# Kernel optimization log

Measured on AMD Instinct MI355X. Metric: run time of the kernel, lower is better.

The kernel has to match this reference:

```python
import math
import jax, jax.numpy as jnp
from jax import lax

D_MODEL = 1024
BATCH = 8
SEQ = 2048
DEPTH = 4

GRID_W = 64
CTX_LEN = 256
EPS = 1e-6
D_RNN = 1024
LRU_BLOCKS = 16
LRU_BW = D_RNN // LRU_BLOCKS
CONV_W = 4
CONV_LEFT = 2
LRU_C = 8.0
ATTN_HEADS = 8
ATTN_DH = D_MODEL // (2 * ATTN_HEADS)
D_QK = ATTN_HEADS * 2 * ATTN_DH
D_V = ATTN_HEADS * 2 * ATTN_DH
Q_BLOCK = 128
ROPE_THETA = 10000.0
ROPE_FREQS = ATTN_DH // 4
PEER_HEADS = 8
N_KEYS = 128
N_EXPERTS = N_KEYS * N_KEYS
PEER_DQ = 128
PEER_TOPK = 16
PEER_CHUNK = 32
D_IN = 2 * D_RNN + 2 * D_QK + D_V + 2 * D_MODEL
SPLIT_AT = (D_RNN, 2 * D_RNN, 2 * D_RNN + D_QK, 2 * D_RNN + 2 * D_QK,
            2 * D_RNN + 2 * D_QK + D_V, 2 * D_RNN + 2 * D_QK + D_V + D_MODEL)


def rmsnorm(x, g):
    xf = x.astype(jnp.float32)
    y = xf * lax.rsqrt(jnp.mean(xf * xf, axis=-1, keepdims=True) + EPS)
    return (y * g.astype(jnp.float32)).astype(x.dtype)


def modulate(h, shift, scale):
    return h * (1.0 + scale) + shift


def dwconv_centred(x, w, b):
    L = x.shape[1]
    xp = jnp.pad(x, ((0, 0), (CONV_LEFT, CONV_W - 1 - CONV_LEFT), (0, 0)))
    y = b
    for k in range(CONV_W):
        y = y + xp[:, k:k + L] * w[k]
    return y


def block_diag_linear(x, w, b):
    B, L, _ = x.shape
    xb = x.reshape(B, L, LRU_BLOCKS, LRU_BW)
    return jnp.einsum('blni,nij->blnj', xb, w).reshape(B, L, D_RNN) + b


def rglru_scan(u, w, b, lam, h0, reverse):
    uf = u.astype(jnp.float32)
    rec = jax.nn.sigmoid(block_diag_linear(u, w[0], b[0]).astype(jnp.float32))
    inp = jax.nn.sigmoid(block_diag_linear(u, w[1], b[1]).astype(jnp.float32))
    log_a = -LRU_C * rec * jax.nn.softplus(-lam.astype(jnp.float32))
    a = jnp.exp(log_a)
    drive = jnp.sqrt(-jnp.expm1(2.0 * log_a)) * (inp * uf)
    edge = -1 if reverse else 0
    drive = drive.at[:, edge].add(a[:, edge] * h0)

    def combine(earlier, later):
        return (earlier[0] * later[0], later[0] * earlier[1] + later[1])

    _, h = lax.associative_scan(combine, (a, drive), reverse=reverse, axis=1)
    return h, (h[:, 0] if reverse else h[:, -1])


def axial_rope_tables(n_tokens):
    rows = n_tokens // GRID_W
    row, col = jnp.meshgrid(jnp.arange(rows), jnp.arange(GRID_W), indexing='ij')
    pos = jnp.stack([row.reshape(-1), col.reshape(-1)], axis=-1).astype(jnp.float32)
    inv = ROPE_THETA ** (-jnp.arange(ROPE_FREQS, dtype=jnp.float32) / ROPE_FREQS)
    ang = pos[:, :, None] * inv
    return jnp.cos(ang), jnp.sin(ang)


def apply_rope(x, cos, sin):
    B, L, H, M, _ = x.shape
    xr = x.astype(jnp.float32).reshape(B, L, H, M, 2, 2, ROPE_FREQS)
    x1, x2 = xr[..., 0, :], xr[..., 1, :]
    c = cos[None, :, None, None]
    s = sin[None, :, None, None]
    out = jnp.stack([x1 * c - x2 * s, x2 * c + x1 * s], axis=-2)
    return out.reshape(x.shape).astype(x.dtype)


def diff_attend(q, k, v, lam):
    B, Lq = q.shape[:2]
    nb = Lq // Q_BLOCK
    qb = q.reshape(B, nb, Q_BLOCK, ATTN_HEADS, 2, ATTN_DH).swapaxes(0, 1)
    vf = v.astype(jnp.float32)

    def one_block(qi):
        s = jnp.einsum('bqhmd,bkhmd->bhmqk', qi, k, preferred_element_type=jnp.float32)
        p = jax.nn.softmax(s, axis=-1)
        w = p[:, :, 0] - lam * p[:, :, 1]
        return jnp.einsum('bhqk,bkhe->bqhe', w, vf)

    o = lax.map(one_block, qb)
    return o.swapaxes(0, 1).reshape(B, Lq, ATTN_HEADS, 2 * ATTN_DH)


def mixer(hx, hc, w_in, conv_w, conv_b, lru_w, lru_b, lru_lam, diff_lam, subln_g,
          w_br_lru, w_br_attn, w_out, lambda_init, cos, sin, update_ctx):
    B, L, _ = hx.shape
    C = hc.shape[1]
    dt = hx.dtype
    ul, gl, ql, kl, vl, gal, gbl = jnp.split(hx @ w_in, SPLIT_AT, axis=-1)
    uc, gc, qc, kc, vc, gac, gbc = jnp.split(hc @ w_in, SPLIT_AT, axis=-1)

    uc = dwconv_centred(uc, conv_w, conv_b)
    ul = dwconv_centred(ul, conv_w, conv_b)
    h0 = jnp.zeros((B, D_RNN), jnp.float32)
    hsum_c = jnp.zeros((B, C, D_RNN), jnp.float32)
    hsum_l = jnp.zeros((B, L, D_RNN), jnp.float32)
    for d, rev in enumerate((False, True)):
        h_c, state_c = rglru_scan(uc, lru_w[d], lru_b[d], lru_lam[d], h0, rev)
        h_l, _ = rglru_scan(ul, lru_w[d], lru_b[d], lru_lam[d], state_c, rev)
        hsum_c = hsum_c + h_c
        hsum_l = hsum_l + h_l

    def lru_branch(hsum, gate):
        return (hsum * jax.nn.gelu(gate.astype(jnp.float32))).astype(dt) @ w_br_lru

    lp = diff_lam.astype(jnp.float32)
    lam = jnp.exp(jnp.sum(lp[0] * lp[1])) - jnp.exp(jnp.sum(lp[2] * lp[3])) + lambda_init
    scale = ATTN_DH ** -0.5
    ql = apply_rope(ql.reshape(B, L, ATTN_HEADS, 2, ATTN_DH), cos, sin) * scale
    kl = apply_rope(kl.reshape(B, L, ATTN_HEADS, 2, ATTN_DH), cos, sin)
    qc = qc.reshape(B, C, ATTN_HEADS, 2, ATTN_DH) * scale
    kc = kc.reshape(B, C, ATTN_HEADS, 2, ATTN_DH)
    vl = vl.reshape(B, L, ATTN_HEADS, 2 * ATTN_DH)
    vc = vc.reshape(B, C, ATTN_HEADS, 2 * ATTN_DH)

    def attn_branch(q, k, v):
        o = rmsnorm(diff_attend(q, k, v, lam), subln_g) * (1.0 - lambda_init)
        return o.reshape(q.shape[0], q.shape[1], D_V).astype(dt) @ w_br_attn

    ya_l = attn_branch(ql, jnp.concatenate([kc, kl], axis=1), jnp.concatenate([vc, vl], axis=1))
    out_l = (jax.nn.sigmoid(gal) * lru_branch(hsum_l, gl) + jax.nn.sigmoid(gbl) * ya_l) @ w_out
    out_c = None
    if update_ctx:
        ya_c = attn_branch(qc, kc, vc)
        out_c = (jax.nn.sigmoid(gac) * lru_branch(hsum_c, gc) + jax.nn.sigmoid(gbc) * ya_c) @ w_out
    return out_l, out_c


def peer_ffn(h, wq, keys, u_tab, v_tab):
    B, L, D = h.shape
    q = (h @ wq).reshape(B, L, PEER_HEADS, 2, PEER_DQ // 2).astype(jnp.float32)
    s = jnp.einsum('blhpd,hpnd->blhpn', q, keys.astype(jnp.float32))
    v_top, i_top = lax.top_k(s, PEER_TOPK)
    cand = v_top[..., 0, :, None] + v_top[..., 1, None, :]
    best, pos = lax.top_k(cand.reshape(B, L, PEER_HEADS, PEER_TOPK * PEER_TOPK), PEER_TOPK)
    i1 = jnp.take_along_axis(i_top[..., 0, :], pos // PEER_TOPK, axis=-1)
    i2 = jnp.take_along_axis(i_top[..., 1, :], pos % PEER_TOPK, axis=-1)
    idx = i1 * N_KEYS + i2
    g = jax.nn.softmax(best, axis=-1)
    nc = L // PEER_CHUNK

    def chunk(a):
        return a.reshape((B, nc, PEER_CHUNK) + a.shape[2:]).swapaxes(0, 1)

    def body(args):
        hc, ic, gc = args
        act = jax.nn.gelu(jnp.einsum('btd,bthkd->bthk', hc, u_tab[ic]).astype(jnp.float32))
        return jnp.einsum('bthk,bthkd->btd', (act * gc).astype(h.dtype), v_tab[ic])

    y = lax.map(body, (chunk(h), chunk(idx), chunk(g)))
    return y.swapaxes(0, 1).reshape(B, L, D)


def setup_inputs(seed: int = 0) -> dict:
    key = jax.random.key(seed)
    ks = jax.random.split(key, 24)

    def nrm(k, shape, s):
        return jax.random.normal(k, shape, jnp.float32) * s

    D = D_MODEL
    u = jax.random.uniform(ks[13], (DEPTH, 2, D_RNN), jnp.float32, minval=0.9, maxval=0.999)
    a = u ** (1.0 / LRU_C)
    return {
        'x': nrm(ks[0], (BATCH, SEQ, D), 1.0),
        'c': nrm(ks[1], (BATCH, D), 1.0),
        'ctx': nrm(ks[2], (BATCH, CTX_LEN, D), 1.0),
        'c_ctx': nrm(ks[3], (D,), 1.0),
        'mod_w': nrm(ks[4], (DEPTH, D, 6 * D), 0.5 * D ** -0.5),
        'mod_b': nrm(ks[5], (DEPTH, 6 * D), 0.01),
        'norm1_g': 1.0 + nrm(ks[6], (DEPTH, D), 0.01),
        'norm2_g': 1.0 + nrm(ks[7], (DEPTH, D), 0.01),
        'w_in': nrm(ks[8], (DEPTH, D, D_IN), D ** -0.5),
        'conv_w': nrm(ks[9], (DEPTH, CONV_W, D_RNN), CONV_W ** -0.5),
        'conv_b': nrm(ks[10], (DEPTH, D_RNN), 0.01),
        'lru_w': nrm(ks[11], (DEPTH, 2, 2, LRU_BLOCKS, LRU_BW, LRU_BW), LRU_BW ** -0.5),
        'lru_b': nrm(ks[12], (DEPTH, 2, 2, D_RNN), 0.01),
        'lru_lam': jnp.log(a) - jnp.log1p(-a),
        'diff_lam': nrm(ks[14], (DEPTH, 4, ATTN_DH), 0.1),
        'subln_g': 1.0 + nrm(ks[15], (DEPTH, 2 * ATTN_DH), 0.01),
        'w_br_lru': nrm(ks[16], (DEPTH, D_RNN, D), D_RNN ** -0.5),
        'w_br_attn': nrm(ks[17], (DEPTH, D_V, D), D_V ** -0.5),
        'w_out': nrm(ks[18], (DEPTH, D, D), D ** -0.5),
        'peer_wq': nrm(ks[19], (DEPTH, D, PEER_HEADS * PEER_DQ), D ** -0.5),
        'peer_keys': nrm(ks[20], (DEPTH, PEER_HEADS, 2, N_KEYS, PEER_DQ // 2), (PEER_DQ // 2) ** -0.5),
        'peer_u': nrm(ks[21], (DEPTH, N_EXPERTS, D), D ** -0.5),
        'peer_v': nrm(ks[22], (DEPTH, N_EXPERTS, D), PEER_HEADS ** -0.5),
        'final_g': 1.0 + nrm(ks[23], (D,), 0.01),
    }


def reference(x, c, ctx, c_ctx, mod_w, mod_b, norm1_g, norm2_g, w_in, conv_w, conv_b,
              lru_w, lru_b, lru_lam, diff_lam, subln_g, w_br_lru, w_br_attn, w_out,
              peer_wq, peer_keys, peer_u, peer_v, final_g):
    L = x.shape[1]
    cos, sin = axial_rope_tables(L)
    s_lat = jax.nn.silu(c)
    s_ctx = jax.nn.silu(c_ctx)
    for li in range(DEPTH):
        update_ctx = li < DEPTH - 1
        lambda_init = 0.8 - 0.6 * math.exp(-0.3 * li)
        m_l = jnp.split((s_lat @ mod_w[li] + mod_b[li])[:, None, :], 6, axis=-1)
        m_c = jnp.split(s_ctx @ mod_w[li] + mod_b[li], 6, axis=-1)
        hx = modulate(rmsnorm(x, norm1_g[li]), m_l[0], m_l[1])
        hc = modulate(rmsnorm(ctx, norm1_g[li]), m_c[0], m_c[1])
        out_l, out_c = mixer(hx, hc, w_in[li], conv_w[li], conv_b[li], lru_w[li], lru_b[li],
                             lru_lam[li], diff_lam[li], subln_g[li], w_br_lru[li], w_br_attn[li],
                             w_out[li], lambda_init, cos, sin, update_ctx)
        x = x + m_l[2] * out_l
        x = x + m_l[5] * peer_ffn(modulate(rmsnorm(x, norm2_g[li]), m_l[3], m_l[4]),
                                  peer_wq[li], peer_keys[li], peer_u[li], peer_v[li])
        if update_ctx:
            ctx = ctx + m_c[2] * out_c
            ctx = ctx + m_c[5] * peer_ffn(modulate(rmsnorm(ctx, norm2_g[li]), m_c[3], m_c[4]),
                                          peer_wq[li], peer_keys[li], peer_u[li], peer_v[li])
    return rmsnorm(x, final_g)
```

## Files before the change

kernel.hip:

```cpp
#include <hip/hip_runtime.h>
#include <cstdio>
#include <cstdint>

#ifndef PROBE_CAT
#define PROBE_CAT 0
#endif
#ifndef PROBE_N
#define PROBE_N 1
#endif
#define PEER_DBG_SIMPLE_REDUCE 0
#define PEER_DBG_NAIVE_EPI 0
#ifndef OPT_LRU
#define OPT_LRU 1
#endif
constexpr int D = 1024, NBATCH = 8, SEQ = 2048, CTXL = 256, DEPTH = 4;
constexpr int ML = NBATCH * SEQ, MC = NBATCH * CTXL, MT = ML + MC;
constexpr int DIN = 7168;
constexpr int C_U = 0, C_GL = 1024, C_Q = 2048, C_K = 3072, C_V = 4096, C_GA = 5120, C_GB = 6144;
constexpr float EPS = 1e-6f;
constexpr int NTHREADS = 512, NWAVES = 8;

typedef unsigned short bf16_t;
__device__ __forceinline__ float bf2f(bf16_t v) { return __uint_as_float(((unsigned)v) << 16); }
__device__ __forceinline__ unsigned pk2(float lo, float hi) { unsigned r; asm("v_cvt_pk_bf16_f32 %0, %1, %2" : "=v"(r) : "v"(lo), "v"(hi)); return r; }
// ... 92 lines not shown
    bf16_t* O; int ldc; const float* bias; int split_cols; size_t split_stride; float scale0;
    __device__ __forceinline__ void operator()(const f32x4 (&acc)[2][2][4][2], const Unit& u, int wr, int wc, int fr, int fq) const {
        const int row0 = u.pm * BM + wr * 64 + fr; int colt = u.pn * BM; bf16_t* base = O;
        float sc = 1.f; if (split_cols) { const int t = colt / split_cols; base += (size_t)t * split_stride; colt -= t * split_cols; if (t == 0) sc = scale0; }
        const int col0 = colt + wc * 32 + 8 * fq, bcol0 = u.pn * BM + wc * 32 + 8 * fq;
        f32x4 bv[2][2];
#pragma unroll
        for (int bj = 0; bj < 2; ++bj)
#pragma unroll
            for (int n = 0; n < 2; ++n) bv[bj][n] = bias ? *(const f32x4*)(bias + bcol0 + bj * HALF + 4 * n) : (f32x4){0.f, 0.f, 0.f, 0.f};
#pragma unroll
        for (int ai = 0; ai < 2; ++ai)
#pragma unroll
            for (int m = 0; m < 4; ++m) { bf16_t* rowp = base + (size_t)(row0 + ai * HALF + m * 16) * ldc + col0;
#pragma unroll
                for (int bj = 0; bj < 2; ++bj) { f32x4 v0 = acc[ai][bj][m][0] + bv[bj][0], v1 = acc[ai][bj][m][1] + bv[bj][1];
                    if (ACT == 1) { f32x2 a = gelu_pk((f32x2){v0[0], v0[1]}), b = gelu_pk((f32x2){v0[2], v0[3]}), c = gelu_pk((f32x2){v1[0], v1[1]}), d = gelu_pk((f32x2){v1[2], v1[3]});
                        v0 = (f32x4){a.x, a.y, b.x, b.y}; v1 = (f32x4){c.x, c.y, d.x, d.y}; }
                    v0 = v0 * sc; v1 = v1 * sc; u32x4 w; w.x = cvt_pk_bf16(v0[0], v0[1]); w.y = cvt_pk_bf16(v0[2], v0[3]); w.z = cvt_pk_bf16(v1[0], v1[1]); w.w = cvt_pk_bf16(v1[2], v1[3]);
                    *(u32x4*)(rowp + bj * HALF) = w; } }
    }
};
__device__ __forceinline__ float bflo(unsigned w) { return __uint_as_float(w << 16); }
__device__ __forceinline__ float bfhi(unsigned w) { return __uint_as_float(w & 0xffff0000u); }
__device__ __forceinline__ float sigm(float x) { return 1.f / (1.f + __expf(-x)); }

struct EpiIn {
    static constexpr bool PERM = true, AFTER_DRAIN = false;
    bf16_t* O; const float* rope;
    __device__ __forceinline__ void operator()(const f32x4 (&acc)[2][2][4][2], const Unit& u, int wr, int wc, int fr, int fq) const {
        const int row0 = u.pm * BM + wr * 64 + fr, col0 = u.pn * BM + wc * 32 + 8 * fq;
        const bool dorope = (u.pn >= 8) && (u.pn < 16) && (u.pm < 64);
        const int i0 = ((wc & 1) << 4) + 4 * fq;
#pragma unroll
        for (int ai = 0; ai < 2; ++ai)
#pragma unroll
            for (int m = 0; m < 4; ++m) { const int row = row0 + ai * HALF + m * 16; bf16_t* rowp = O + (size_t)row * DIN + col0;
                f32x4 r0 = {1.f, 0.f, 1.f, 0.f}, r1 = {1.f, 0.f, 1.f, 0.f};
                if (dorope) { const f32x4* rp = (const f32x4*)(rope + ((size_t)(row & 2047) * 32 + i0) * 2); r0 = rp[0]; r1 = rp[1]; }
#pragma unroll
                for (int bj = 0; bj < 2; ++bj) { f32x4 v0 = acc[ai][bj][m][0], v1 = acc[ai][bj][m][1];
                    if (dorope) { f32x4 a, b;
                        a[0] = v0[0] * r0[0] - v0[1] * r0[1]; a[1] = v0[1] * r0[0] + v0[0] * r0[1]; a[2] = v0[2] * r0[2] - v0[3] * r0[3]; a[3] = v0[3] * r0[2] + v0[2] * r0[3];
                        b[0] = v1[0] * r1[0] - v1[1] * r1[1]; b[1] = v1[1] * r1[0] + v1[0] * r1[1]; b[2] = v1[2] * r1[2] - v1[3] * r1[3]; b[3] = v1[3] * r1[2] + v1[2] * r1[3];
                        v0 = a; v1 = b; }
                    u32x4 w; w.x = cvt_pk_bf16(v0[0], v0[1]); w.y = cvt_pk_bf16(v0[2], v0[3]); w.z = cvt_pk_bf16(v1[0], v1[1]); w.w = cvt_pk_bf16(v1[2], v1[3]);
                    *(u32x4*)(rowp + bj * HALF) = w; } }
    }
};
struct EpiPlain {
    static constexpr bool PERM = true, AFTER_DRAIN = false;
    bf16_t* O;
    __device__ __forceinline__ void operator()(const f32x4 (&acc)[2][2][4][2], const Unit& u, int wr, int wc, int fr, int fq) const {
        const int row0 = u.pm * BM + wr * 64 + fr, col0 = u.pn * BM + wc * 32 + 8 * fq;
#pragma unroll
        for (int ai = 0; ai < 2; ++ai)
#pragma unroll
            for (int m = 0; m < 4; ++m) { bf16_t* rowp = O + (size_t)(row0 + ai * HALF + m * 16) * D + col0;
#pragma unroll
                for (int bj = 0; bj < 2; ++bj) { const f32x4 v0 = acc[ai][bj][m][0], v1 = acc[ai][bj][m][1];
                    u32x4 w; w.x = cvt_pk_bf16(v0[0], v0[1]); w.y = cvt_pk_bf16(v0[2], v0[3]); w.z = cvt_pk_bf16(v1[0], v1[1]); w.w = cvt_pk_bf16(v1[2], v1[3]);
                    *(u32x4*)(rowp + bj * HALF) = w; } }
    }
};
template <bool ADD> struct EpiBr {
    static constexpr bool PERM = true, AFTER_DRAIN = false;
    const bf16_t* PROJ; bf16_t* MIX; int gcol;
    __device__ __forceinline__ void operator()(const f32x4 (&acc)[2][2][4][2], const Unit& u, int wr, int wc, int fr, int fq) const {
        const int row0 = u.pm * BM + wr * 64 + fr, col0 = u.pn * BM + wc * 32 + 8 * fq;
#pragma unroll
        for (int ai = 0; ai < 2; ++ai)
#pragma unroll
            for (int m = 0; m < 4; ++m) { const int row = row0 + ai * HALF + m * 16; bf16_t* rowp = MIX + (size_t)row * D + col0; const bf16_t* gp = PROJ + (size_t)row * DIN + gcol + col0;
#pragma unroll
                for (int bj = 0; bj < 2; ++bj) { const f32x4 v0 = acc[ai][bj][m][0], v1 = acc[ai][bj][m][1]; const u32x4 g = *(const u32x4*)(gp + bj * HALF);
                    float o[8] = {sigm(bflo(g.x)) * v0[0], sigm(bfhi(g.x)) * v0[1], sigm(bflo(g.y)) * v0[2], sigm(bfhi(g.y)) * v0[3], sigm(bflo(g.z)) * v1[0], sigm(bfhi(g.z)) * v1[1], sigm(bflo(g.w)) * v1[2], sigm(bfhi(g.w)) * v1[3]};
                    if (ADD) { const u32x4 q = *(const u32x4*)(rowp + bj * HALF); o[0] += bflo(q.x); o[1] += bfhi(q.x); o[2] += bflo(q.y); o[3] += bfhi(q.y); o[4] += bflo(q.z); o[5] += bfhi(q.z); o[6] += bflo(q.w); o[7] += bfhi(q.w); }
                    u32x4 w; w.x = cvt_pk_bf16(o[0], o[1]); w.y = cvt_pk_bf16(o[2], o[3]); w.z = cvt_pk_bf16(o[4], o[5]); w.w = cvt_pk_bf16(o[6], o[7]);
// ... 210 lines not shown
        }
    }
    __syncthreads();
}

template <int O> __device__ __forceinline__ float swz_xor(float v) { return __uint_as_float((unsigned)__builtin_amdgcn_ds_swizzle((int)__float_as_uint(v), (O << 10) | 0x1F)); }
template <int O> __device__ __forceinline__ int swz_xor_i(int v) { return __builtin_amdgcn_ds_swizzle(v, (O << 10) | 0x1F); }
__device__ __forceinline__ float wave_sum(float v) {
    v += swz_xor<1>(v); v += swz_xor<2>(v); v += swz_xor<4>(v); v += swz_xor<8>(v); v += swz_xor<16>(v);
    auto rr = __builtin_amdgcn_permlane32_swap(__float_as_uint(v), __float_as_uint(v), false, false);
    return __uint_as_float(rr[0]) + __uint_as_float(rr[1]);
}

__device__ __forceinline__ void ph_norm(const P& p, int bid, int nb, const float* g, int li, int sh_i, int sc_i, int Mrows, bf16_t* out, bool from_inputs) {
    const int lane = otid() & 63, wave = otid() >> 6; const float* X = (const float*)(p.ws + WS_X); const float* MOD = (const float*)(p.ws + WS_MOD);
    for (int row = bid * 8 + wave; row < Mrows; row += nb * 8) {
        const float4* xr = (const float4*)(from_inputs ? (row < ML ? p.x + (size_t)row * D : p.ctx + (size_t)(row - ML) * D) : X + (size_t)row * D); float4 v[4]; float ss = 0;
#pragma unroll
        for (int j = 0; j < 4; ++j) { v[j] = xr[64 * j + lane]; ss += v[j].x * v[j].x + v[j].y * v[j].y + v[j].z * v[j].z + v[j].w * v[j].w; }
        const float rs = rsqrtf(wave_sum(ss) * (1.f / D) + EPS);
        const float* mrow = MOD + ((size_t)li * 9 + row_mod_idx(row)) * 6144;
#pragma unroll
        for (int j = 0; j < 4; ++j) { const int c0 = (64 * j + lane) * 4; const float4 gg = *(const float4*)(g + c0), sh = *(const float4*)(mrow + sh_i * 1024 + c0), sc = *(const float4*)(mrow + sc_i * 1024 + c0);
            ushort4 o; o.x = f2bf(v[j].x * rs * gg.x * (1.f + sc.x) + sh.x); o.y = f2bf(v[j].y * rs * gg.y * (1.f + sc.y) + sh.y); o.z = f2bf(v[j].z * rs * gg.z * (1.f + sc.z) + sh.z); o.w = f2bf(v[j].w * rs * gg.w * (1.f + sc.w) + sh.w);
            *(ushort4*)(out + (size_t)row * D + c0) = o; }
    }
}
namespace att {
using bf16x8 = __attribute__((ext_vector_type(8))) short;
using s16x4  = __attribute__((ext_vector_type(4))) short;
using f32x16 = __attribute__((ext_vector_type(16))) float;
using u32x4  = __attribute__((ext_vector_type(4))) unsigned;
constexpr int QBLK = 32, KVBLK = 64;
constexpr float C2 = 0.125f * 1.4426950408889634f;
constexpr int KSLOT = 8192;
constexpr int OFF_K = 0, OFF_V = 3 * KSLOT, OFF_WS = OFF_V + 6 * KSLOT, OFF_OST = OFF_WS + 8 * 256, LDS_TOTAL = OFF_OST + 8 * 8192;
#define AT_SBAR() __builtin_amdgcn_sched_barrier(0)
#define AT_PIN(x) asm volatile("" : "+v"(x))
#define AT_MFMA(a, b, c) __builtin_amdgcn_mfma_f32_32x32x16_bf16(a, b, c, 0, 0, 0)
#define AT_WAIT_BAR(N) asm volatile("s_waitcnt vmcnt(" #N ") lgkmcnt(0)\n\ts_barrier" ::: "memory")
__device__ __forceinline__ int crow(int r, int hi) { return (r & 3) + 8 * (r >> 2) + 4 * hi; }
__device__ __forceinline__ unsigned cvtpk(float lo, float hi) { unsigned r; asm("v_cvt_pk_bf16_f32 %0, %1, %2" : "=v"(r) : "v"(lo), "v"(hi)); return r; }
__device__ __forceinline__ void glds16(unsigned voff, const void* sbase, unsigned lds_base) {
    unsigned sv; asm volatile("s_mov_b32 %0, m0\n\ts_mov_b32 m0, %3\n\ts_nop 0\n\tglobal_load_lds_dwordx4 %1, %2\n\ts_mov_b32 m0, %0" : "=&s"(sv) : "v"(voff), "s"(sbase), "s"(lds_base) : "memory"); }
typedef __attribute__((address_space(3))) const char* lds_cptr;
typedef short v4i16_t __attribute__((ext_vector_type(4)));
__device__ __forceinline__ void kload2(bf16x8* kf, lds_cptr kp, int d0) { kf[2 * d0] = *(const __attribute__((address_space(3))) bf16x8*)(kp + d0 * 2048); kf[2 * d0 + 1] = *(const __attribute__((address_space(3))) bf16x8*)(kp + d0 * 2048 + 512); }
__device__ __forceinline__ s16x4 vtr(lds_cptr p) { return __builtin_bit_cast(s16x4, __builtin_amdgcn_ds_read_tr16_b64_v4i16((__attribute__((address_space(3))) v4i16_t*)p)); }
#define AT_MX3(a, b, c) __builtin_fmaxf(__builtin_fmaxf((a), (b)), (c))
__device__ __forceinline__ float rowmax(const f32x16& p0, const f32x16& p1) {
    float a = AT_MX3(p0[0], p0[1], p1[0]), b = AT_MX3(p0[2], p0[3], p1[1]); a = AT_MX3(a, p1[2], p1[3]);
#pragma unroll
    for (int r = 4; r < 16; r += 4) { a = AT_MX3(a, p0[r], p0[r + 1]); b = AT_MX3(b, p0[r + 2], p0[r + 3]); a = AT_MX3(a, p1[r], p1[r + 1]); b = AT_MX3(b, p1[r + 2], p1[r + 3]); }
    float m = __builtin_fmaxf(a, b); auto rr = __builtin_amdgcn_permlane32_swap(__float_as_uint(m), __float_as_uint(m), false, false);
    return __builtin_fmaxf(__uint_as_float(rr[0]), __uint_as_float(rr[1])); }

__device__ __forceinline__ void attn_unit(const bf16_t* __restrict__ PROJ, bf16_t* __restrict__ ATT, float* stash, int h, int qrow0, int NT, int ctx0, int lat0,
                                          float lam, float osc, const float* __restrict__ sg, char* lds) {
  const int tid = otid(), lane = tid & 63, r32 = lane & 31, hi = lane >> 5; const int wid = __builtin_amdgcn_readfirstlane(tid >> 6);
  const unsigned lds0 = (unsigned)(uintptr_t)lds; float* wsf = (float*)(lds + OFF_WS) + wid * 64;
  const unsigned kdst = lds0 + OFF_K + wid * 1024, vdst = lds0 + OFF_V + wid * 1024;
  const lds_cptr vp0 = (lds_cptr)lds + OFF_V + ((lane >> 4) & 1) * 32 + (lane & 3) * 8 + (4 * hi + ((lane & 15) >> 2)) * 64;
  const lds_cptr kp0 = (lds_cptr)lds + OFF_K + hi * 1024 + r32 * 16;
  const unsigned voffV = (unsigned)(((16 * (wid & 3) + (lane >> 2)) * DIN + C_V + h * 128 + (wid >> 2) * 32 + (lane & 3) * 8) * 2);
  f32x16 o[4];
  const int moff0 = wid * 64 * 64 + lane;
#define AT_TBASE(t) ((const char*)PROJ + (size_t)((t) < 4 ? ctx0 + (t) * 64 : lat0 + ((t) - 4) * 64) * (size_t)(DIN * 2))
#define AT_RFL(x) ((unsigned)__builtin_amdgcn_readfirstlane((int)(x)))
#define AT_DMA_K(t, slot) glds16(voffK, AT_TBASE(t), AT_RFL(kdst + (slot)))
#define AT_DMA_V(t, slot) do { const char* tb_ = AT_TBASE(t); glds16(voffV, tb_, AT_RFL(vdst + 2 * (slot))); glds16(voffV, tb_ + 128, AT_RFL(vdst + 2 * (slot) + 8192)); } while (0)
  for (int m = 0; m < 2; ++m) {
    const unsigned voffK = (unsigned)((lane * DIN + C_K + h * 128 + m * 64 + wid * 8) * 2);
    __syncthreads();
    AT_DMA_K(0, 0); AT_DMA_V(0, 0); AT_DMA_K(1, KSLOT);
    bf16x8 qr[4];
    { const bf16_t* Qw = PROJ + (size_t)(qrow0 + wid * QBLK + r32) * DIN + C_Q + h * 128 + m * 64 + hi * 8;
#pragma unroll
      for (int d0 = 0; d0 < 4; ++d0) qr[d0] = *reinterpret_cast<const bf16x8*>(Qw + d0 * 16); }
    float mhat = 0.f, l_reg = 0.f;
#pragma unroll
    for (int d = 0; d < 4; ++d) o[d] = f32x16{};
    const f32x16 zero16 = f32x16{};
    bool resc = false;
    f32x16 pA0, pA1, pB0, pB1; bf16x8 kf[8]; s16x4 vlo[8], vhi[8]; u32x4 pw0, pw1, pw2, pw3;
    int sl_prev = 0, sl_cur = 0, sl_next = KSLOT;
#define AT_ROT() do { sl_prev = sl_cur; sl_cur = sl_next; sl_next = (sl_next == 2 * KSLOT) ? 0 : sl_next + KSLOT; } while (0)
#define AT_EX(v) __builtin_amdgcn_exp2f(__builtin_fmaf((v), C2, nmh))
#define AT_RESC() do { if (resc) { _Pragma("unroll") for (int d_ = 0; d_ < 4; ++d_) _Pragma("unroll") for (int r = 0; r < 16; ++r) o[d_][r] *= wsf[crow(r, hi)]; } } while (0)
    AT_DMA_K(2, 2 * KSLOT);
    AT_WAIT_BAR(4);
    _Pragma("unroll") for (int d0 = 0; d0 < 4; ++d0) kload2(kf, kp0, d0);
    pA0 = AT_MFMA(kf[0], qr[0], zero16); pA1 = AT_MFMA(kf[1], qr[0], zero16); pA0 = AT_MFMA(kf[2], qr[1], pA0); pA1 = AT_MFMA(kf[3], qr[1], pA1);
    pA0 = AT_MFMA(kf[4], qr[2], pA0); pA1 = AT_MFMA(kf[5], qr[2], pA1); pA0 = AT_MFMA(kf[6], qr[3], pA0); pA1 = AT_MFMA(kf[7], qr[3], pA1);
    { const float rm = rowmax(pA0, pA1); mhat = rm * C2; const float nmh = -mhat;
#pragma unroll
      for (int r = 0; r < 16; ++r) { pA0[r] = AT_EX(pA0[r]); pA1[r] = AT_EX(pA1[r]); } }
    AT_WAIT_BAR(0);
    AT_DMA_K(3, 0); AT_DMA_V(1, KSLOT); AT_ROT();
    _Pragma("unroll") for (int d0 = 0; d0 < 4; ++d0) kload2(kf, kp0 + sl_cur, d0);
    AT_WAIT_BAR(3);
#define AT_PKW(P, i) cvtpk(P[i], P[i + 1])
#define AT_PAF(k) __builtin_bit_cast(bf16x8, pw##k)
#define AT_VFR(i) (bf16x8){vlo[i][0], vlo[i][1], vlo[i][2], vlo[i][3], vhi[i][0], vhi[i][1], vhi[i][2], vhi[i][3]}
#define AT_VRD(i) do { vlo[i] = vtr(vp_ + (((i) >> 2) * 4096 + ((i) & 3) * 1024)); vhi[i] = vtr(vp_ + (((i) >> 2) * 4096 + ((i) & 3) * 1024 + 512)); } while (0)
#define AT_VRDX(i) do { vlo[i] = vtr(vp_ + ((((i) >> 2) + 2) * 4096 + ((i) & 3) * 1024)); vhi[i] = vtr(vp_ + ((((i) >> 2) + 2) * 4096 + ((i) & 3) * 1024 + 512)); AT_SBAR(); } while (0)
#define AT_KRD(G, d0) do { if (G) { kload2(kf, kp0 + sl_next, d0); AT_SBAR(); } } while (0)
#define AT_GAPA(MF, a0, a1, a2, a3, W0, W1, PW) do { MF; sacc += a0; sacc += a1; sacc += a2; sacc += a3; W0; W1; AT_PIN(PW); AT_PIN(sacc); AT_SBAR(); } while (0)
#define AT_GAPB(MF, X, i) do { MF; X[i] = AT_EX(X[i]); X[i + 1] = AT_EX(X[i + 1]); AT_PIN(X); AT_SBAR(); } while (0)
#define AT_STEP(C0, C1, P0, P1, t, GK, GV, GL) do { AT_SBAR(); \
    const lds_cptr vp_ = vp0 + 2 * sl_prev; \
    AT_VRD(0); AT_SBAR(); float sacc = P0[0] + P0[1]; \
                          AT_GAPA(C0 = AT_MFMA(kf[0], qr[0], zero16), P0[2], P0[3], P0[4], P0[5],     pw0[0] = AT_PKW(P0, 0),  pw0[1] = AT_PKW(P0, 2),  pw0); \
    AT_VRD(4); AT_SBAR(); AT_GAPA(C1 = AT_MFMA(kf[1], qr[0], zero16), P0[6], P0[7], P0[8], P0[9],     pw0[2] = AT_PKW(P0, 4),  pw0[3] = AT_PKW(P0, 6),  pw0); \
    AT_VRD(1); AT_SBAR(); AT_GAPA(C0 = AT_MFMA(kf[2], qr[1], C0),     P0[10], P0[11], P0[12], P0[13], pw1[0] = AT_PKW(P0, 8),  pw1[1] = AT_PKW(P0, 10), pw1); \
    AT_VRD(5); AT_SBAR(); AT_GAPA(C1 = AT_MFMA(kf[3], qr[1], C1),     P0[14], P0[15], P1[0], P1[1],   pw1[2] = AT_PKW(P0, 12), pw1[3] = AT_PKW(P0, 14), pw1); \
    AT_VRD(2); AT_SBAR(); AT_GAPA(C0 = AT_MFMA(kf[4], qr[2], C0),     P1[2], P1[3], P1[4], P1[5],     pw2[0] = AT_PKW(P1, 0),  pw2[1] = AT_PKW(P1, 2),  pw2); \
    AT_VRD(6); AT_SBAR(); AT_GAPA(C1 = AT_MFMA(kf[5], qr[2], C1),     P1[6], P1[7], P1[8], P1[9],     pw2[2] = AT_PKW(P1, 4),  pw2[3] = AT_PKW(P1, 6),  pw2); \
    AT_VRD(3); AT_SBAR(); AT_GAPA(C0 = AT_MFMA(kf[6], qr[3], C0),     P1[10], P1[11], P1[12], P1[13], pw3[0] = AT_PKW(P1, 8),  pw3[1] = AT_PKW(P1, 10), pw3); \
    AT_VRD(7); AT_SBAR(); AT_GAPA(C1 = AT_MFMA(kf[7], qr[3], C1),     P1[14], P1[15], 0.f, 0.f,       pw3[2] = AT_PKW(P1, 12), pw3[3] = AT_PKW(P1, 14), pw3); \
    l_reg += sacc; \
    if (GK) AT_DMA_K((t) + 3, sl_cur); if (GV) AT_DMA_V((t) + 1, sl_next);                                \
    { const float rm = __builtin_fmaf(rowmax(C0, C1), C2, -mhat); resc = false;                         \
      if (__builtin_expect(__any(rm > 8.f), 0)) { const float dl = __builtin_fmaxf(rm, 0.f); mhat += dl;     \
          const float f = __builtin_amdgcn_exp2f(-dl); l_reg *= f; if (hi == 0) wsf[r32] = f; resc = true; } } \
    const float nmh = -mhat; AT_SBAR(); \
    AT_GAPB(o[0] = AT_MFMA(AT_PAF(0), AT_VFR(0), o[0]), C0, 0);  AT_VRDX(0); AT_GAPB(o[1] = AT_MFMA(AT_PAF(0), AT_VFR(4), o[1]), C0, 2);  AT_VRDX(4); \
    AT_GAPB(o[0] = AT_MFMA(AT_PAF(1), AT_VFR(1), o[0]), C0, 4);  AT_VRDX(1); AT_GAPB(o[1] = AT_MFMA(AT_PAF(1), AT_VFR(5), o[1]), C0, 6);  AT_VRDX(5); \
    AT_GAPB(o[0] = AT_MFMA(AT_PAF(2), AT_VFR(2), o[0]), C0, 8);  AT_VRDX(2); AT_GAPB(o[1] = AT_MFMA(AT_PAF(2), AT_VFR(6), o[1]), C0, 10); AT_VRDX(6); \
    AT_GAPB(o[0] = AT_MFMA(AT_PAF(3), AT_VFR(3), o[0]), C0, 12); AT_VRDX(3); AT_GAPB(o[1] = AT_MFMA(AT_PAF(3), AT_VFR(7), o[1]), C0, 14); AT_VRDX(7); \
    AT_GAPB(o[2] = AT_MFMA(AT_PAF(0), AT_VFR(0), o[2]), C1, 0);  AT_KRD(GL, 0); AT_GAPB(o[3] = AT_MFMA(AT_PAF(0), AT_VFR(4), o[3]), C1, 2);  AT_KRD(GL, 1); \
    AT_GAPB(o[2] = AT_MFMA(AT_PAF(1), AT_VFR(1), o[2]), C1, 4);  AT_KRD(GL, 2); AT_GAPB(o[3] = AT_MFMA(AT_PAF(1), AT_VFR(5), o[3]), C1, 6);  AT_KRD(GL, 3); \
    AT_GAPB(o[2] = AT_MFMA(AT_PAF(2), AT_VFR(2), o[2]), C1, 8);  AT_GAPB(o[3] = AT_MFMA(AT_PAF(2), AT_VFR(6), o[3]), C1, 10); \
    AT_GAPB(o[2] = AT_MFMA(AT_PAF(3), AT_VFR(3), o[2]), C1, 12); AT_GAPB(o[3] = AT_MFMA(AT_PAF(3), AT_VFR(7), o[3]), C1, 14); \
    } while (0)
    int t = 1;
    for (; t + 5 < NT; t += 2) {
        AT_STEP(pB0, pB1, pA0, pA1, t, true, true, true);     AT_WAIT_BAR(3); AT_RESC(); AT_ROT();
        AT_STEP(pA0, pA1, pB0, pB1, t + 1, true, true, true); AT_WAIT_BAR(3); AT_RESC(); AT_ROT();
    }
#define AT_ENDW(tt) do { if ((tt) + 3 < NT) { AT_WAIT_BAR(3); } else if ((tt) + 2 < NT) { AT_WAIT_BAR(2); } else { AT_WAIT_BAR(0); } } while (0)
    for (; t + 1 < NT; t += 2) {
        AT_STEP(pB0, pB1, pA0, pA1, t, (t + 3 < NT), (t + 1 < NT), (t + 1 < NT));         AT_ENDW(t);     AT_RESC(); AT_ROT();
        AT_STEP(pA0, pA1, pB0, pB1, t + 1, (t + 4 < NT), (t + 2 < NT), (t + 2 < NT));     AT_ENDW(t + 1); AT_RESC(); AT_ROT();
    }
    AT_STEP(pB0, pB1, pA0, pA1, NT - 1, false, false, false); AT_RESC();
    { float sacc = pB0[0] + pB0[1];
#pragma unroll
      for (int r = 2; r < 16; ++r) sacc += pB0[r];
#pragma unroll
      for (int r = 0; r < 16; ++r) sacc += pB1[r];
      l_reg += sacc;
      pw0 = (u32x4){AT_PKW(pB0, 0), AT_PKW(pB0, 2), AT_PKW(pB0, 4), AT_PKW(pB0, 6)}; pw1 = (u32x4){AT_PKW(pB0, 8), AT_PKW(pB0, 10), AT_PKW(pB0, 12), AT_PKW(pB0, 14)};
      pw2 = (u32x4){AT_PKW(pB1, 0), AT_PKW(pB1, 2), AT_PKW(pB1, 4), AT_PKW(pB1, 6)}; pw3 = (u32x4){AT_PKW(pB1, 8), AT_PKW(pB1, 10), AT_PKW(pB1, 12), AT_PKW(pB1, 14)};
      const lds_cptr vp_ = vp0 + 2 * sl_cur; _Pragma("unroll") for (int i = 0; i < 8; ++i) AT_VRD(i);
      o[0] = AT_MFMA(AT_PAF(0), AT_VFR(0), o[0]); o[1] = AT_MFMA(AT_PAF(0), AT_VFR(4), o[1]); o[0] = AT_MFMA(AT_PAF(1), AT_VFR(1), o[0]); o[1] = AT_MFMA(AT_PAF(1), AT_VFR(5), o[1]);
      o[0] = AT_MFMA(AT_PAF(2), AT_VFR(2), o[0]); o[1] = AT_MFMA(AT_PAF(2), AT_VFR(6), o[1]); o[0] = AT_MFMA(AT_PAF(3), AT_VFR(3), o[0]); o[1] = AT_MFMA(AT_PAF(3), AT_VFR(7), o[1]);
      AT_SBAR();
      _Pragma("unroll") for (int i = 0; i < 8; ++i) AT_VRDX(i);
      o[2] = AT_MFMA(AT_PAF(0), AT_VFR(0), o[2]); o[3] = AT_MFMA(AT_PAF(0), AT_VFR(4), o[3]); o[2] = AT_MFMA(AT_PAF(1), AT_VFR(1), o[2]); o[3] = AT_MFMA(AT_PAF(1), AT_VFR(5), o[3]);
      o[2] = AT_MFMA(AT_PAF(2), AT_VFR(2), o[2]); o[3] = AT_MFMA(AT_PAF(2), AT_VFR(6), o[3]); o[2] = AT_MFMA(AT_PAF(3), AT_VFR(3), o[2]); o[3] = AT_MFMA(AT_PAF(3), AT_VFR(7), o[3]); }
    { auto rr = __builtin_amdgcn_permlane32_swap(__float_as_uint(l_reg), __float_as_uint(l_reg), false, false); l_reg = __uint_as_float(rr[0]) + __uint_as_float(rr[1]); }
    if (hi == 0) wsf[32 + r32] = l_reg;
    asm volatile("s_waitcnt lgkmcnt(0)" ::: "memory");
    float rli[16];
#pragma unroll
    for (int r = 0; r < 16; ++r) rli[r] = __builtin_amdgcn_rcpf(wsf[32 + crow(r, hi)]);
    if (m == 0) {
#pragma unroll
      for (int d0 = 0; d0 < 4; ++d0) { int mo_ = moff0 + d0 * 1024; asm volatile("" : "+v"(mo_)); float* ms = stash + mo_;
#pragma unroll
        for (int r = 0; r < 16; ++r) ms[r * 64] = o[d0][r] * rli[r]; }
    } else {
#pragma unroll
      for (int d0 = 0; d0 < 4; ++d0) { int mo_ = moff0 + d0 * 1024; asm volatile("" : "+v"(mo_)); const float* ms = stash + mo_;
#pragma unroll
        for (int r = 0; r < 16; ++r) o[d0][r] = ms[r * 64] - lam * (o[d0][r] * rli[r]); }
    }
#undef AT_ROT
#undef AT_EX
#undef AT_RESC
#undef AT_PKW
#undef AT_PAF
#undef AT_VFR
#undef AT_VRD
#undef AT_VRDX
#undef AT_KRD
#undef AT_GAPA
#undef AT_GAPB
#undef AT_STEP
#undef AT_ENDW
  }
#undef AT_TBASE
#undef AT_RFL
#undef AT_DMA_K
#undef AT_DMA_V
  float rs[16];
#pragma unroll
  for (int r = 0; r < 16; ++r) { float s = o[0][r] * o[0][r] + o[1][r] * o[1][r] + o[2][r] * o[2][r] + o[3][r] * o[3][r];
    s += swz_xor<1>(s); s += swz_xor<2>(s); s += swz_xor<4>(s); s += swz_xor<8>(s); s += swz_xor<16>(s);
    rs[r] = rsqrtf(s * (1.f / 128.f) + EPS) * osc; }
  float sgv[4];
#pragma unroll
  for (int d0 = 0; d0 < 4; ++d0) sgv[d0] = sg[d0 * 32 + r32];
  bf16_t* stg = (bf16_t*)(lds + OFF_OST) + wid * 4096;
#pragma unroll
  for (int r = 0; r < 16; ++r) { const int orow = crow(r, hi);
#pragma unroll
    for (int d0 = 0; d0 < 4; ++d0) stg[orow * 128 + d0 * 32 + r32] = f2bf(o[d0][r] * rs[r] * sgv[d0]); }
  asm volatile("s_waitcnt lgkmcnt(0)" ::: "memory");
  bf16_t* Ow = ATT + (size_t)(qrow0 + wid * QBLK) * D + h * 128;
#pragma unroll
  for (int i = 0; i < 8; ++i) { const int row = i * 4 + (lane >> 4), ch = lane & 15; const u32x4 v = *(const u32x4*)(stg + row * 128 + ch * 8); *(u32x4*)(Ow + (size_t)row * D + ch * 8) = v; }
}
#undef AT_SBAR
#undef AT_PIN
#undef AT_MFMA
#undef AT_WAIT_BAR
#undef AT_MX3
}
// ... 562 lines not shown
```

Measured before the change: 6.003 ms.

## Fold softmax scale into Q projection and seed QK MFMA with negative max

After: 5.925 ms. No clear change (-1.3%).

```diff
diff --git a/kernel.hip b/kernel.hip
--- a/kernel.hip
+++ b/kernel.hip
@@ -148,6 +148,7 @@
         const int row0 = u.pm * BM + wr * 64 + fr, col0 = u.pn * BM + wc * 32 + 8 * fq;
         const bool dorope = (u.pn >= 8) && (u.pn < 16) && (u.pm < 64);
         const int i0 = ((wc & 1) << 4) + 4 * fq;
+        const bool qscale = (u.pn >= 8) && (u.pn < 12); constexpr float QSC = 0.125f * 1.4426950408889634f;
 #pragma unroll
         for (int ai = 0; ai < 2; ++ai)
 #pragma unroll
@@ -160,6 +161,7 @@
                         a[0] = v0[0] * r0[0] - v0[1] * r0[1]; a[1] = v0[1] * r0[0] + v0[0] * r0[1]; a[2] = v0[2] * r0[2] - v0[3] * r0[3]; a[3] = v0[3] * r0[2] + v0[2] * r0[3];
                         b[0] = v1[0] * r1[0] - v1[1] * r1[1]; b[1] = v1[1] * r1[0] + v1[0] * r1[1]; b[2] = v1[2] * r1[2] - v1[3] * r1[3]; b[3] = v1[3] * r1[2] + v1[2] * r1[3];
                         v0 = a; v1 = b; }
+                    if (qscale) { v0 *= QSC; v1 *= QSC; }
                     u32x4 w; w.x = cvt_pk_bf16(v0[0], v0[1]); w.y = cvt_pk_bf16(v0[2], v0[3]); w.z = cvt_pk_bf16(v1[0], v1[1]); w.w = cvt_pk_bf16(v1[2], v1[3]);
                     *(u32x4*)(rowp + bj * HALF) = w; } }
     }
@@ -436,7 +438,6 @@
 using f32x16 = __attribute__((ext_vector_type(16))) float;
 using u32x4  = __attribute__((ext_vector_type(4))) unsigned;
 constexpr int QBLK = 32, KVBLK = 64;
-constexpr float C2 = 0.125f * 1.4426950408889634f;
 constexpr int KSLOT = 8192;
 constexpr int OFF_K = 0, OFF_V = 3 * KSLOT, OFF_WS = OFF_V + 6 * KSLOT, OFF_OST = OFF_WS + 8 * 256, LDS_TOTAL = OFF_OST + 8 * 8192;
 #define AT_SBAR() __builtin_amdgcn_sched_barrier(0)
@@ -462,7 +463,7 @@
 __device__ __forceinline__ void attn_unit(const bf16_t* __restrict__ PROJ, bf16_t* __restrict__ ATT, float* stash, int h, int qrow0, int NT, int ctx0, int lat0,
                                           float lam, float osc, const float* __restrict__ sg, char* lds) {
   const int tid = otid(), lane = tid & 63, r32 = lane & 31, hi = lane >> 5; const int wid = __builtin_amdgcn_readfirstlane(tid >> 6);
-  const unsigned lds0 = (unsigned)(uintptr_t)lds; float* wsf = (float*)(lds + OFF_WS) + wid * 64;
+  const unsigned lds0 = (unsigned)__builtin_amdgcn_readfirstlane((int)(unsigned)(uintptr_t)lds); float* wsf = (float*)(lds + OFF_WS) + wid * 64;
   const unsigned kdst = lds0 + OFF_K + wid * 1024, vdst = lds0 + OFF_V + wid * 1024;
   const lds_cptr vp0 = (lds_cptr)lds + OFF_V + ((lane >> 4) & 1) * 32 + (lane & 3) * 8 + (4 * hi + ((lane & 15) >> 2)) * 64;
   const lds_cptr kp0 = (lds_cptr)lds + OFF_K + hi * 1024 + r32 * 16;
@@ -484,21 +485,24 @@
     float mhat = 0.f, l_reg = 0.f;
 #pragma unroll
     for (int d = 0; d < 4; ++d) o[d] = f32x16{};
-    const f32x16 zero16 = f32x16{};
+    f32x16 negm;
     bool resc = false;
-    f32x16 pA0, pA1, pB0, pB1; bf16x8 kf[8]; s16x4 vlo[8], vhi[8]; u32x4 pw0, pw1, pw2, pw3;
+    f32x16 pA0, pA1, pB0, pB1; bf16x8 kf[8]; s16x4 vlo[4], vhi[4]; u32x4 pw0, pw1, pw2, pw3;
     int sl_prev = 0, sl_cur = 0, sl_next = KSLOT;
 #define AT_ROT() do { sl_prev = sl_cur; sl_cur = sl_next; sl_next = (sl_next == 2 * KSLOT) ? 0 : sl_next + KSLOT; } while (0)
-#define AT_EX(v) __builtin_amdgcn_exp2f(__builtin_fmaf((v), C2, nmh))
+#define AT_EX(v) __builtin_amdgcn_exp2f(v)
 #define AT_RESC() do { if (resc) { _Pragma("unroll") for (int d_ = 0; d_ < 4; ++d_) _Pragma("unroll") for (int r = 0; r < 16; ++r) o[d_][r] *= wsf[crow(r, hi)]; } } while (0)
     AT_DMA_K(2, 2 * KSLOT);
     AT_WAIT_BAR(4);
     _Pragma("unroll") for (int d0 = 0; d0 < 4; ++d0) kload2(kf, kp0, d0);
-    pA0 = AT_MFMA(kf[0], qr[0], zero16); pA1 = AT_MFMA(kf[1], qr[0], zero16); pA0 = AT_MFMA(kf[2], qr[1], pA0); pA1 = AT_MFMA(kf[3], qr[1], pA1);
+    pA0 = AT_MFMA(kf[0], qr[0], f32x16{}); pA1 = AT_MFMA(kf[1], qr[0], f32x16{}); pA0 = AT_MFMA(kf[2], qr[1], pA0); pA1 = AT_MFMA(kf[3], qr[1], pA1);
     pA0 = AT_MFMA(kf[4], qr[2], pA0); pA1 = AT_MFMA(kf[5], qr[2], pA1); pA0 = AT_MFMA(kf[6], qr[3], pA0); pA1 = AT_MFMA(kf[7], qr[3], pA1);
-    { const float rm = rowmax(pA0, pA1); mhat = rm * C2; const float nmh = -mhat;
-#pragma unroll
-      for (int r = 0; r < 16; ++r) { pA0[r] = AT_EX(pA0[r]); pA1[r] = AT_EX(pA1[r]); } }
+    { const float rm = rowmax(pA0, pA1); mhat = rm;
+#pragma unroll
+      for (int r = 0; r < 16; ++r) negm[r] = -mhat;
+      asm volatile("" : "+v"(negm));
+#pragma unroll
+      for (int r = 0; r < 16; ++r) { pA0[r] = AT_EX(pA0[r] - rm); pA1[r] = AT_EX(pA1[r] - rm); } }
     AT_WAIT_BAR(0);
     AT_DMA_K(3, 0); AT_DMA_V(1, KSLOT); AT_ROT();
     _Pragma("unroll") for (int d0 = 0; d0 < 4; ++d0) kload2(kf, kp0 + sl_cur, d0);
@@ -506,36 +510,46 @@
 #define AT_PKW(P, i) cvtpk(P[i], P[i + 1])
 #define AT_PAF(k) __builtin_bit_cast(bf16x8, pw##k)
 #define AT_VFR(i) (bf16x8){vlo[i][0], vlo[i][1], vlo[i][2], vlo[i][3], vhi[i][0], vhi[i][1], vhi[i][2], vhi[i][3]}
-#define AT_VRD(i) do { vlo[i] = vtr(vp_ + (((i) >> 2) * 4096 + ((i) & 3) * 1024)); vhi[i] = vtr(vp_ + (((i) >> 2) * 4096 + ((i) & 3) * 1024 + 512)); } while (0)
-#define AT_VRDX(i) do { vlo[i] = vtr(vp_ + ((((i) >> 2) + 2) * 4096 + ((i) & 3) * 1024)); vhi[i] = vtr(vp_ + ((((i) >> 2) + 2) * 4096 + ((i) & 3) * 1024 + 512)); AT_SBAR(); } while (0)
-#define AT_KRD(G, d0) do { if (G) { kload2(kf, kp0 + sl_next, d0); AT_SBAR(); } } while (0)
+#define AT_VRDS(s, db, ks) do { vlo[s] = vtr(vp_ + ((db) * 4096 + (ks) * 1024)); vhi[s] = vtr(vp_ + ((db) * 4096 + (ks) * 1024 + 512)); } while (0)
+#define AT_KRD1(G, j) do { if (G) kf[j] = *(const __attribute__((address_space(3))) bf16x8*)(kp0 + sl_next + ((j) >> 1) * 2048 + ((j) & 1) * 512); } while (0)
 #define AT_GAPA(MF, a0, a1, a2, a3, W0, W1, PW) do { MF; sacc += a0; sacc += a1; sacc += a2; sacc += a3; W0; W1; AT_PIN(PW); AT_PIN(sacc); AT_SBAR(); } while (0)
 #define AT_GAPB(MF, X, i) do { MF; X[i] = AT_EX(X[i]); X[i + 1] = AT_EX(X[i + 1]); AT_PIN(X); AT_SBAR(); } while (0)
 #define AT_STEP(C0, C1, P0, P1, t, GK, GV, GL) do { AT_SBAR(); \
     const lds_cptr vp_ = vp0 + 2 * sl_prev; \
-    AT_VRD(0); AT_SBAR(); float sacc = P0[0] + P0[1]; \
-                          AT_GAPA(C0 = AT_MFMA(kf[0], qr[0], zero16), P0[2], P0[3], P0[4], P0[5],     pw0[0] = AT_PKW(P0, 0),  pw0[1] = AT_PKW(P0, 2),  pw0); \
-    AT_VRD(4); AT_SBAR(); AT_GAPA(C1 = AT_MFMA(kf[1], qr[0], zero16), P0[6], P0[7], P0[8], P0[9],     pw0[2] = AT_PKW(P0, 4),  pw0[3] = AT_PKW(P0, 6),  pw0); \
-    AT_VRD(1); AT_SBAR(); AT_GAPA(C0 = AT_MFMA(kf[2], qr[1], C0),     P0[10], P0[11], P0[12], P0[13], pw1[0] = AT_PKW(P0, 8),  pw1[1] = AT_PKW(P0, 10), pw1); \
-    AT_VRD(5); AT_SBAR(); AT_GAPA(C1 = AT_MFMA(kf[3], qr[1], C1),     P0[14], P0[15], P1[0], P1[1],   pw1[2] = AT_PKW(P0, 12), pw1[3] = AT_PKW(P0, 14), pw1); \
-    AT_VRD(2); AT_SBAR(); AT_GAPA(C0 = AT_MFMA(kf[4], qr[2], C0),     P1[2], P1[3], P1[4], P1[5],     pw2[0] = AT_PKW(P1, 0),  pw2[1] = AT_PKW(P1, 2),  pw2); \
-    AT_VRD(6); AT_SBAR(); AT_GAPA(C1 = AT_MFMA(kf[5], qr[2], C1),     P1[6], P1[7], P1[8], P1[9],     pw2[2] = AT_PKW(P1, 4),  pw2[3] = AT_PKW(P1, 6),  pw2); \
-    AT_VRD(3); AT_SBAR(); AT_GAPA(C0 = AT_MFMA(kf[6], qr[3], C0),     P1[10], P1[11], P1[12], P1[13], pw3[0] = AT_PKW(P1, 8),  pw3[1] = AT_PKW(P1, 10), pw3); \
-    AT_VRD(7); AT_SBAR(); AT_GAPA(C1 = AT_MFMA(kf[7], qr[3], C1),     P1[14], P1[15], 0.f, 0.f,       pw3[2] = AT_PKW(P1, 12), pw3[3] = AT_PKW(P1, 14), pw3); \
+    float sacc = P0[0] + P0[1]; \
+    AT_GAPA(C0 = AT_MFMA(kf[0], qr[0], negm), P0[2], P0[3], P0[4], P0[5],     pw0[0] = AT_PKW(P0, 0),  pw0[1] = AT_PKW(P0, 2),  pw0); \
+    AT_GAPA(C1 = AT_MFMA(kf[1], qr[0], negm), P0[6], P0[7], P0[8], P0[9],     pw0[2] = AT_PKW(P0, 4),  pw0[3] = AT_PKW(P0, 6),  pw0); \
+    AT_GAPA(C0 = AT_MFMA(kf[2], qr[1], C0),   P0[10], P0[11], P0[12], P0[13], pw1[0] = AT_PKW(P0, 8),  pw1[1] = AT_PKW(P0, 10), pw1); \
+    AT_GAPA(C1 = AT_MFMA(kf[3], qr[1], C1),   P0[14], P0[15], P1[0], P1[1],   pw1[2] = AT_PKW(P0, 12), pw1[3] = AT_PKW(P0, 14), pw1); \
+    AT_VRDS(0, 0, 0); AT_SBAR(); AT_GAPA(C0 = AT_MFMA(kf[4], qr[2], C0),   P1[2], P1[3], P1[4], P1[5],     pw2[0] = AT_PKW(P1, 0),  pw2[1] = AT_PKW(P1, 2),  pw2); \
+    AT_VRDS(1, 1, 0); AT_SBAR(); AT_GAPA(C1 = AT_MFMA(kf[5], qr[2], C1),   P1[6], P1[7], P1[8], P1[9],     pw2[2] = AT_PKW(P1, 4),  pw2[3] = AT_PKW(P1, 6),  pw2); \
+    AT_VRDS(2, 0, 1); AT_SBAR(); AT_GAPA(C0 = AT_MFMA(kf[6], qr[3], C0),   P1[10], P1[11], P1[12], P1[13], pw3[0] = AT_PKW(P1, 8),  pw3[1] = AT_PKW(P1, 10), pw3); \
+    AT_VRDS(3, 1, 1); AT_SBAR(); AT_GAPA(C1 = AT_MFMA(kf[7], qr[3], C1),   P1[14], P1[15], 0.f, 0.f,       pw3[2] = AT_PKW(P1, 12), pw3[3] = AT_PKW(P1, 14), pw3); \
     l_reg += sacc; \
     if (GK) AT_DMA_K((t) + 3, sl_cur); if (GV) AT_DMA_V((t) + 1, sl_next);                                \
-    { const float rm = __builtin_fmaf(rowmax(C0, C1), C2, -mhat); resc = false;                         \
+    { const float rm = rowmax(C0, C1); resc = false;                                                    \
       if (__builtin_expect(__any(rm > 8.f), 0)) { const float dl = __builtin_fmaxf(rm, 0.f); mhat += dl;     \
+          _Pragma("unroll") for (int r = 0; r < 16; ++r) { C0[r] -= dl; C1[r] -= dl; } \
+          _Pragma("unroll") for (int r = 0; r < 16; ++r) negm[r] = -mhat; \
+          asm volatile("" : "+v"(negm)); \
           const float f = __builtin_amdgcn_exp2f(-dl); l_reg *= f; if (hi == 0) wsf[r32] = f; resc = true; } } \
-    const float nmh = -mhat; AT_SBAR(); \
-    AT_GAPB(o[0] = AT_MFMA(AT_PAF(0), AT_VFR(0), o[0]), C0, 0);  AT_VRDX(0); AT_GAPB(o[1] = AT_MFMA(AT_PAF(0), AT_VFR(4), o[1]), C0, 2);  AT_VRDX(4); \
-    AT_GAPB(o[0] = AT_MFMA(AT_PAF(1), AT_VFR(1), o[0]), C0, 4);  AT_VRDX(1); AT_GAPB(o[1] = AT_MFMA(AT_PAF(1), AT_VFR(5), o[1]), C0, 6);  AT_VRDX(5); \
-    AT_GAPB(o[0] = AT_MFMA(AT_PAF(2), AT_VFR(2), o[0]), C0, 8);  AT_VRDX(2); AT_GAPB(o[1] = AT_MFMA(AT_PAF(2), AT_VFR(6), o[1]), C0, 10); AT_VRDX(6); \
-    AT_GAPB(o[0] = AT_MFMA(AT_PAF(3), AT_VFR(3), o[0]), C0, 12); AT_VRDX(3); AT_GAPB(o[1] = AT_MFMA(AT_PAF(3), AT_VFR(7), o[1]), C0, 14); AT_VRDX(7); \
-    AT_GAPB(o[2] = AT_MFMA(AT_PAF(0), AT_VFR(0), o[2]), C1, 0);  AT_KRD(GL, 0); AT_GAPB(o[3] = AT_MFMA(AT_PAF(0), AT_VFR(4), o[3]), C1, 2);  AT_KRD(GL, 1); \
-    AT_GAPB(o[2] = AT_MFMA(AT_PAF(1), AT_VFR(1), o[2]), C1, 4);  AT_KRD(GL, 2); AT_GAPB(o[3] = AT_MFMA(AT_PAF(1), AT_VFR(5), o[3]), C1, 6);  AT_KRD(GL, 3); \
-    AT_GAPB(o[2] = AT_MFMA(AT_PAF(2), AT_VFR(2), o[2]), C1, 8);  AT_GAPB(o[3] = AT_MFMA(AT_PAF(2), AT_VFR(6), o[3]), C1, 10); \
-    AT_GAPB(o[2] = AT_MFMA(AT_PAF(3), AT_VFR(3), o[2]), C1, 12); AT_GAPB(o[3] = AT_MFMA(AT_PAF(3), AT_VFR(7), o[3]), C1, 14); \
+    AT_SBAR(); \
+    AT_GAPB(o[0] = AT_MFMA(AT_PAF(0), AT_VFR(0), o[0]), C0, 0);  AT_VRDS(0, 0, 2); AT_SBAR(); \
+    AT_GAPB(o[1] = AT_MFMA(AT_PAF(0), AT_VFR(1), o[1]), C0, 2);  AT_VRDS(1, 1, 2); AT_SBAR(); \
+    AT_GAPB(o[0] = AT_MFMA(AT_PAF(1), AT_VFR(2), o[0]), C0, 4);  AT_VRDS(2, 0, 3); AT_SBAR(); \
+    AT_GAPB(o[1] = AT_MFMA(AT_PAF(1), AT_VFR(3), o[1]), C0, 6);  AT_VRDS(3, 1, 3); AT_SBAR(); \
+    AT_GAPB(o[0] = AT_MFMA(AT_PAF(2), AT_VFR(0), o[0]), C0, 8);  AT_VRDS(0, 2, 0); AT_KRD1(GL, 0); AT_SBAR(); \
+    AT_GAPB(o[1] = AT_MFMA(AT_PAF(2), AT_VFR(1), o[1]), C0, 10); AT_VRDS(1, 3, 0); AT_KRD1(GL, 1); AT_SBAR(); \
+    AT_GAPB(o[0] = AT_MFMA(AT_PAF(3), AT_VFR(2), o[0]), C0, 12); AT_VRDS(2, 2, 1); AT_KRD1(GL, 2); AT_SBAR(); \
+    AT_GAPB(o[1] = AT_MFMA(AT_PAF(3), AT_VFR(3), o[1]), C0, 14); AT_VRDS(3, 3, 1); AT_KRD1(GL, 3); AT_SBAR(); \
+    AT_GAPB(o[2] = AT_MFMA(AT_PAF(0), AT_VFR(0), o[2]), C1, 0);  AT_VRDS(0, 2, 2); AT_KRD1(GL, 4); AT_SBAR(); \
+    AT_GAPB(o[3] = AT_MFMA(AT_PAF(0), AT_VFR(1), o[3]), C1, 2);  AT_VRDS(1, 3, 2); AT_KRD1(GL, 5); AT_SBAR(); \
+    AT_GAPB(o[2] = AT_MFMA(AT_PAF(1), AT_VFR(2), o[2]), C1, 4);  AT_VRDS(2, 2, 3); AT_KRD1(GL, 6); AT_SBAR(); \
+    AT_GAPB(o[3] = AT_MFMA(AT_PAF(1), AT_VFR(3), o[3]), C1, 6);  AT_VRDS(3, 3, 3); AT_KRD1(GL, 7); AT_SBAR(); \
+    AT_GAPB(o[2] = AT_MFMA(AT_PAF(2), AT_VFR(0), o[2]), C1, 8);  \
+    AT_GAPB(o[3] = AT_MFMA(AT_PAF(2), AT_VFR(1), o[3]), C1, 10); \
+    AT_GAPB(o[2] = AT_MFMA(AT_PAF(3), AT_VFR(2), o[2]), C1, 12); \
+    AT_GAPB(o[3] = AT_MFMA(AT_PAF(3), AT_VFR(3), o[3]), C1, 14); \
     } while (0)
     int t = 1;
     for (; t + 5 < NT; t += 2) {
@@ -556,13 +570,12 @@
       l_reg += sacc;
       pw0 = (u32x4){AT_PKW(pB0, 0), AT_PKW(pB0, 2), AT_PKW(pB0, 4), AT_PKW(pB0, 6)}; pw1 = (u32x4){AT_PKW(pB0, 8), AT_PKW(pB0, 10), AT_PKW(pB0, 12), AT_PKW(pB0, 14)};
       pw2 = (u32x4){AT_PKW(pB1, 0), AT_PKW(pB1, 2), AT_PKW(pB1, 4), AT_PKW(pB1, 6)}; pw3 = (u32x4){AT_PKW(pB1, 8), AT_PKW(pB1, 10), AT_PKW(pB1, 12), AT_PKW(pB1, 14)};
-      const lds_cptr vp_ = vp0 + 2 * sl_cur; _Pragma("unroll") for (int i = 0; i < 8; ++i) AT_VRD(i);
-      o[0] = AT_MFMA(AT_PAF(0), AT_VFR(0), o[0]); o[1] = AT_MFMA(AT_PAF(0), AT_VFR(4), o[1]); o[0] = AT_MFMA(AT_PAF(1), AT_VFR(1), o[0]); o[1] = AT_MFMA(AT_PAF(1), AT_VFR(5), o[1]);
-      o[0] = AT_MFMA(AT_PAF(2), AT_VFR(2), o[0]); o[1] = AT_MFMA(AT_PAF(2), AT_VFR(6), o[1]); o[0] = AT_MFMA(AT_PAF(3), AT_VFR(3), o[0]); o[1] = AT_MFMA(AT_PAF(3), AT_VFR(7), o[1]);
-      AT_SBAR();
-      _Pragma("unroll") for (int i = 0; i < 8; ++i) AT_VRDX(i);
-      o[2] = AT_MFMA(AT_PAF(0), AT_VFR(0), o[2]); o[3] = AT_MFMA(AT_PAF(0), AT_VFR(4), o[3]); o[2] = AT_MFMA(AT_PAF(1), AT_VFR(1), o[2]); o[3] = AT_MFMA(AT_PAF(1), AT_VFR(5), o[3]);
-      o[2] = AT_MFMA(AT_PAF(2), AT_VFR(2), o[2]); o[3] = AT_MFMA(AT_PAF(2), AT_VFR(6), o[3]); o[2] = AT_MFMA(AT_PAF(3), AT_VFR(3), o[2]); o[3] = AT_MFMA(AT_PAF(3), AT_VFR(7), o[3]); }
+      const lds_cptr vp_ = vp0 + 2 * sl_cur;
+#define AT_DR4(OA, OB, DA, DB, K0, K1) do { AT_VRDS(0, DA, K0); AT_VRDS(1, DB, K0); AT_VRDS(2, DA, K1); AT_VRDS(3, DB, K1); \
+      OA = AT_MFMA(AT_PAF(K0), AT_VFR(0), OA); OB = AT_MFMA(AT_PAF(K0), AT_VFR(1), OB); OA = AT_MFMA(AT_PAF(K1), AT_VFR(2), OA); OB = AT_MFMA(AT_PAF(K1), AT_VFR(3), OB); AT_SBAR(); } while (0)
+      AT_DR4(o[0], o[1], 0, 1, 0, 1); AT_DR4(o[0], o[1], 0, 1, 2, 3); AT_DR4(o[2], o[3], 2, 3, 0, 1); AT_DR4(o[2], o[3], 2, 3, 2, 3);
+#undef AT_DR4
+    }
     { auto rr = __builtin_amdgcn_permlane32_swap(__float_as_uint(l_reg), __float_as_uint(l_reg), false, false); l_reg = __uint_as_float(rr[0]) + __uint_as_float(rr[1]); }
     if (hi == 0) wsf[32 + r32] = l_reg;
     asm volatile("s_waitcnt lgkmcnt(0)" ::: "memory");
@@ -586,9 +599,8 @@
 #undef AT_PKW
 #undef AT_PAF
 #undef AT_VFR
-#undef AT_VRD
-#undef AT_VRDX
-#undef AT_KRD
+#undef AT_VRDS
+#undef AT_KRD1
 #undef AT_GAPA
 #undef AT_GAPB
 #undef AT_STEP
```
